# Kernel tuning notes

Measured on AMD Instinct MI355X. Metric: run time of the kernel, lower is better.

Reference implementation:

```python
import math
import jax, jax.numpy as jnp
from jax import lax

D_MODEL = 1024
BATCH = 4
SEQ = 4096
DEPTH = 2

GRID_W = 64
CTX_LEN = 256
HEAD_DIM = 64
ATTN_SCALE = HEAD_DIM ** -0.5
Q_BLOCK = 128
ROPE_BASE = 10000.0
ROPE_AXIS_DIM = HEAD_DIM // 2
ROPE_PAIRS_PER_AXIS = ROPE_AXIS_DIM // 2
EPS = 1e-6

POOL_WINDOWS = (2, 4, 8, 16)
POOL_GROUPS = len(POOL_WINDOWS)
POOL_WIDTH = D_MODEL // 2
POOL_GROUP_DIM = POOL_WIDTH // POOL_GROUPS

DIFF_HEADS = D_MODEL // 256
DIFF_WIDTH = DIFF_HEADS * 2 * HEAD_DIM

GQA_HEADS = D_MODEL // 128
GQA_KV_HEADS = GQA_HEADS // 4
GQA_GROUP = GQA_HEADS // GQA_KV_HEADS
GQA_WIDTH = GQA_HEADS * HEAD_DIM
GQA_KV_WIDTH = GQA_KV_HEADS * HEAD_DIM

N_BRANCH = 3
D_FF = 4 * D_MODEL

Q_SIDE_SPLITS = (POOL_WIDTH, POOL_WIDTH + DIFF_WIDTH, POOL_WIDTH + DIFF_WIDTH + GQA_WIDTH)
KV_OFF = POOL_WIDTH + DIFF_WIDTH + GQA_WIDTH + N_BRANCH * D_MODEL
KV_SPLITS = (DIFF_WIDTH, 2 * DIFF_WIDTH, 2 * DIFF_WIDTH + GQA_KV_WIDTH)
IN_WIDTH = KV_OFF + 2 * DIFF_WIDTH + 2 * GQA_KV_WIDTH


def _rms_norm(x, g):
    xf = x.astype(jnp.float32)
    y = xf * lax.rsqrt(jnp.mean(xf * xf, axis=-1, keepdims=True) + EPS)
    return (y * g.astype(jnp.float32)).astype(x.dtype)


def _modulate(h, shift, scale):
    return h * (1 + scale) + shift


def _rope_tables(rows):
    row = jnp.repeat(jnp.arange(rows), GRID_W).astype(jnp.float32)
    col = jnp.tile(jnp.arange(GRID_W), rows).astype(jnp.float32)
    inv = 1.0 / (ROPE_BASE ** (jnp.arange(ROPE_PAIRS_PER_AXIS, dtype=jnp.float32) * 2.0 / ROPE_AXIS_DIM))
    ang = jnp.concatenate([row[:, None] * inv, col[:, None] * inv], axis=-1)
    return jnp.cos(ang), jnp.sin(ang)


def _rope(x, cos, sin):
    xf = x.astype(jnp.float32).reshape(x.shape[:-1] + (HEAD_DIM // 2, 2))
    x0, x1 = xf[..., 0], xf[..., 1]
    out = jnp.stack([x0 * cos - x1 * sin, x0 * sin + x1 * cos], axis=-1)
    return out.reshape(x.shape).astype(x.dtype)


def _heads(x, n):
    b, l, w = x.shape
    return x.reshape(b, l, n, w // n).transpose(0, 2, 1, 3)


def _merge_heads(o):
    b, h, l, d = o.shape
    return o.transpose(0, 2, 1, 3).reshape(b, l, h * d)


def _probs(s):
    return jax.nn.softmax(s.astype(jnp.float32) * ATTN_SCALE, axis=-1)


def _sweep_query_blocks(block_fn, queries):
    n = queries[0].shape[-2]
    nb = n // Q_BLOCK

    def split(q):
        q = q.reshape(q.shape[:-2] + (nb, Q_BLOCK, q.shape[-1]))
        return jnp.moveaxis(q, -3, 0)

    out = lax.map(lambda blk: block_fn(*blk), tuple(split(q) for q in queries))
    out = jnp.moveaxis(out, 0, -3)
    return out.reshape(out.shape[:-3] + (n, out.shape[-1]))


def _pool_mixer(z, w_grp, scale):
    b, l, _ = z.shape
    zg = z.reshape(b, l, POOL_GROUPS, POOL_GROUP_DIM)
    zf = zg.astype(jnp.float32)
    cs = jnp.concatenate([jnp.zeros((b, 1, POOL_GROUPS, POOL_GROUP_DIM), jnp.float32),
                          jnp.cumsum(zf, axis=1)], axis=1)
    t = jnp.arange(l)
    means = []
    for g, w in enumerate(POOL_WINDOWS):
        lo = jnp.clip(t - w // 2, 0, l)
        hi = jnp.clip(t + w // 2, 0, l)
        cnt = (hi - lo).astype(jnp.float32)[None, :, None]
        means.append((cs[:, hi, g] - cs[:, lo, g]) / cnt)
    pooled = (jnp.stack(means, axis=2) - zf).astype(z.dtype)
    mixed = jnp.einsum('blgc,gcd->blgd', pooled, w_grp)
    return mixed.reshape(b, l, POOL_WIDTH) * scale


def _diff_lambda(lq1, lk1, lq2, lk2, lam_init):
    def e(a, b):
        return jnp.exp(jnp.sum(a.astype(jnp.float32) * b.astype(jnp.float32)))
    return e(lq1, lk1) - e(lq2, lk2) + lam_init


def _diff_attention(q1, q2, k1, k2, v, lam, sub_gain, lam_init):
    def block(a, b):
        p = (_probs(jnp.einsum('bhqd,bhkd->bhqk', a, k1))
             - lam * _probs(jnp.einsum('bhqd,bhkd->bhqk', b, k2)))
        return jnp.einsum('bhqk,bhkd->bhqd', p.astype(v.dtype), v)

    o = _sweep_query_blocks(block, (q1, q2))
    o = _rms_norm(o, sub_gain) * (1.0 - lam_init)
    return _merge_heads(o)


def _gq_attention(q, k, v):
    b, h, l, d = q.shape
    qg = q.reshape(b, GQA_KV_HEADS, GQA_GROUP, l, d)

    def block(a):
        p = _probs(jnp.einsum('bhgqd,bhkd->bhgqk', a, k))
        return jnp.einsum('bhgqk,bhkd->bhgqd', p.astype(v.dtype), v)

    o = _sweep_query_blocks(block, (qg,))
    return _merge_heads(o.reshape(b, h, l, d))


def _kv_heads(kv_part, k_gain, cos, sin):
    dk, dv, gk, gv = jnp.split(kv_part, KV_SPLITS, axis=-1)
    dk = _heads(dk, DIFF_HEADS)
    k1, k2 = dk[..., :HEAD_DIM], dk[..., HEAD_DIM:]
    dv = _heads(dv, DIFF_HEADS)
    gk = _rms_norm(_heads(gk, GQA_KV_HEADS), k_gain)
    gv = _heads(gv, GQA_KV_HEADS)
    if cos is not None:
        k1, k2, gk = _rope(k1, cos, sin), _rope(k2, cos, sin), _rope(gk, cos, sin)
    return (k1, k2, dv, gk, gv)


def _mix(q_part, keys, lp, lam, lam_init, cos, sin):
    pool_in, dq, gq, gates = jnp.split(q_part, Q_SIDE_SPLITS, axis=-1)
    k1, k2, dv, gk, gv = keys
    dq = _heads(dq, DIFF_HEADS)
    q1, q2 = dq[..., :HEAD_DIM], dq[..., HEAD_DIM:]
    gq = _rms_norm(_heads(gq, GQA_HEADS), lp['gqa_q_norm'])
    if cos is not None:
        q1, q2, gq = _rope(q1, cos, sin), _rope(q2, cos, sin), _rope(gq, cos, sin)
    pool_out = _pool_mixer(pool_in, lp['w_pool_grp'], lp['pool_scale'])
    diff_out = _diff_attention(q1, q2, k1, k2, dv, lam, lp['diff_subln'], lam_init)
    gqa_out = _gq_attention(gq, gk, gv)
    b, l, _ = gates.shape
    g = jax.nn.sigmoid(gates.reshape(b, l, N_BRANCH, D_MODEL))
    merged = (g[:, :, 0] * (pool_out @ lp['w_pool_out'])
              + g[:, :, 1] * (diff_out @ lp['w_diff_out'])
              + g[:, :, 2] * (gqa_out @ lp['w_gqa_out']))
    return merged @ lp['w_o']


def _mlp(h, w1, w2):
    return jnp.square(jax.nn.relu(h @ w1)) @ w2


def _layer(x, ctx, c, c_ctx, lp, lam_init, cos, sin, update_ctx):
    sh_a, sc_a, gt_a, sh_f, sc_f, gt_f = jnp.split(
        (jax.nn.silu(c) @ lp['w_mod'] + lp['b_mod'])[:, None, :], 6, axis=-1)
    csh_a, csc_a, cgt_a, csh_f, csc_f, cgt_f = jnp.split(
        jax.nn.silu(c_ctx) @ lp['w_mod'] + lp['b_mod'], 6, axis=-1)
    lam = _diff_lambda(lp['lambda_q1'], lp['lambda_k1'], lp['lambda_q2'], lp['lambda_k2'], lam_init)

    h_lat = _modulate(_rms_norm(x, lp['g_pre_mix']), sh_a, sc_a)
    h_ctx = _modulate(_rms_norm(ctx, lp['g_pre_mix']), csh_a, csc_a)

    p_lat = h_lat @ lp['w_in']
    p_ctx = h_ctx @ lp['w_in'] if update_ctx else h_ctx @ lp['w_in'][:, KV_OFF:]
    ctx_kv = _kv_heads(p_ctx[..., -(IN_WIDTH - KV_OFF):], lp['gqa_k_norm'], None, None)
    lat_kv = _kv_heads(p_lat[..., KV_OFF:], lp['gqa_k_norm'], cos, sin)
    keys = tuple(jnp.concatenate([kc, kl], axis=2) for kc, kl in zip(ctx_kv, lat_kv))

    y_lat = _mix(p_lat[..., :KV_OFF], keys, lp, lam, lam_init, cos, sin)
    x = x + gt_a * _rms_norm(y_lat, lp['g_post_mix'])
    hf = _modulate(_rms_norm(x, lp['g_pre_ffn']), sh_f, sc_f)
    x = x + gt_f * _rms_norm(_mlp(hf, lp['w_ff1'], lp['w_ff2']), lp['g_post_ffn'])

    if update_ctx:
        y_ctx = _mix(p_ctx[..., :KV_OFF], ctx_kv, lp, lam, lam_init, None, None)
        ctx = ctx + cgt_a * _rms_norm(y_ctx, lp['g_post_mix'])
        hc = _modulate(_rms_norm(ctx, lp['g_pre_ffn']), csh_f, csc_f)
        ctx = ctx + cgt_f * _rms_norm(_mlp(hc, lp['w_ff1'], lp['w_ff2']), lp['g_post_ffn'])
    return x, ctx


def setup_inputs(seed: int = 0) -> dict:
    key = jax.random.key(seed)
    ks = jax.random.split(key, 32)

    def nrm(k, shape, scale):
        return jax.random.normal(k, shape, jnp.float32) * scale

    def gain(k, shape):
        return 1.0 + 0.02 * jax.random.normal(k, shape, jnp.float32)

    return {
        'x': nrm(ks[0], (BATCH, SEQ, D_MODEL), 1.0),
        'c': nrm(ks[1], (BATCH, D_MODEL), 1.0),
        'ctx': nrm(ks[2], (BATCH, CTX_LEN, D_MODEL), 1.0),
        'c_ctx': nrm(ks[3], (D_MODEL,), 1.0),
        'w_mod': nrm(ks[4], (DEPTH, D_MODEL, 6 * D_MODEL), D_MODEL ** -0.5),
        'b_mod': nrm(ks[5], (DEPTH, 6 * D_MODEL), 0.01),
        'g_pre_mix': gain(ks[6], (DEPTH, D_MODEL)),
        'g_post_mix': gain(ks[7], (DEPTH, D_MODEL)),
        'g_pre_ffn': gain(ks[8], (DEPTH, D_MODEL)),
        'g_post_ffn': gain(ks[9], (DEPTH, D_MODEL)),
        'w_in': nrm(ks[10], (DEPTH, D_MODEL, IN_WIDTH), D_MODEL ** -0.5),
        'w_pool_grp': nrm(ks[11], (DEPTH, POOL_GROUPS, POOL_GROUP_DIM, POOL_GROUP_DIM), POOL_GROUP_DIM ** -0.5),
        'pool_scale': gain(ks[12], (DEPTH, POOL_WIDTH)),
        'lambda_q1': nrm(ks[13], (DEPTH, HEAD_DIM), 0.1),
        'lambda_k1': nrm(ks[14], (DEPTH, HEAD_DIM), 0.1),
        'lambda_q2': nrm(ks[15], (DEPTH, HEAD_DIM), 0.1),
        'lambda_k2': nrm(ks[16], (DEPTH, HEAD_DIM), 0.1),
        'diff_subln': gain(ks[17], (DEPTH, 2 * HEAD_DIM)),
        'gqa_q_norm': gain(ks[18], (DEPTH, HEAD_DIM)),
# ... rest of the reference not shown
```

## Files before the change

kernel.hip:

```cpp
#include <hip/hip_runtime.h>
#include <hip/hip_cooperative_groups.h>
#include <cstdio>
#include <cstdint>

namespace pg8 {
#define PG8_LAS __attribute__((address_space(3)))
typedef unsigned short bf16_t;
typedef short bf16x8 __attribute__((ext_vector_type(8)));
typedef float f32x4 __attribute__((ext_vector_type(4)));
typedef unsigned u32x4 __attribute__((ext_vector_type(4)));
constexpr int BM = 256, BK = 64, HALF = 128, HTB = HALF * BK * 2  , STAGE_BYTES = 8 * HTB, NXCD = 8, WGM = 8;

__host__ __device__ __forceinline__ int lds_byte(int r, int c) { const int st = (r >> 4) * 2 + (c >> 5), rr = r & 15, cc = c & 31, ob = rr * 64 + cc * 2; return st * 1024 + (ob ^ (((ob >> 9) & 1) << 5)); }
__host__ __device__ __forceinline__ void stage_rc(int b, int& R, int& C) { const int st = b / 1024, sb = b % 1024, swz = sb ^ (((sb >> 9) & 1) << 5); R = (st >> 1) * 16 + swz / 64; C = (st & 1) * 32 + (swz % 64) / 2; }
__host__ __device__ __forceinline__ int perm32(int rho) { const int n = rho >> 4, i = rho & 15; return 8 * (i >> 2) + 4 * n + (i & 3); }

struct Unit { const char* A; const char* B; int lda, ldb, nt, pm, pn, seg; };
struct Gemm { const bf16_t* A; const bf16_t* Bt; int M, N, K; };

struct StaticOrder {
    int nM, nN, nwg, G, c;
    __host__ __device__ void init(int M, int N, int G_, int c_) { nM = M / BM; nN = N / BM; nwg = nM * nN; G = G_; c = c_; }
    __host__ __device__ bool next(int i, Unit& u) const {
        const long L = (long)i * G + c; if (L >= nwg) return false;
        int wgid = (int)L; { const int q = nwg / NXCD, r = nwg % NXCD, xcd = wgid % NXCD, off = wgid / NXCD; wgid = (xcd < r ? xcd * (q + 1) : r * (q + 1) + (xcd - r) * q) + off; }
        const int nig = WGM * nN, gid = wgid / nig, fm = gid * WGM, gsz = (nM - fm) < WGM ? (nM - fm) : WGM;
        u.pm = fm + ((wgid % nig) % gsz); u.pn = (wgid % nig) / gsz; return true;
    }
    __device__ __forceinline__ void a_ready(const Unit&) const {}
    __device__ __forceinline__ void done(const Unit&) const {}
};

__device__ __forceinline__ unsigned cvt_pk_bf16(float lo, float hi) { unsigned r; asm volatile("v_cvt_pk_bf16_f32 %0, %1, %2" : "=v"(r) : "v"(lo), "v"(hi)); return r; }
typedef float f32x2 __attribute__((ext_vector_type(2)));
template <class Epi, class Sched, bool ALIGN_EPI = false, bool SP2 = false>
__device__ __forceinline__ void gemm_phase(PG8_LAS unsigned char* lds, const Sched& S, const Epi& E) {
    int tid_l = threadIdx.x; asm volatile("" : "+v"(tid_l)); const int tid = tid_l, wid = __builtin_amdgcn_readfirstlane(tid >> 6), lane = tid & 63, wr = wid >> 2, wc = wid & 3, fr = lane & 15, fq = lane >> 4;
    unsigned rA[2], rB[2], c2[2];
#pragma unroll
    for (int i = 0; i < 2; ++i) { int R, C; stage_rc(tid * 16 + i * 8192, R, C); const int Rb = Epi::PERM ? ((R & ~31) + perm32(R & 31)) : R;
        rA[i] = (unsigned)R; rB[i] = (unsigned)Rb; c2[i] = (unsigned)C * 2u; }
    const size_t kstep = (size_t)(BK * 2);
    const unsigned ldsw = (unsigned)wid * 1024u;
    const int aoff = lds_byte(wr * 64 + fr, fq * 8), boff = lds_byte(wc * 32 + fr, fq * 8);
#define PG8_SA(b, h) (((b) * 2 + (h)) * HTB)
#define PG8_SB(b, h) ((4 + (b) * 2 + (h)) * HTB)
#define PG8_STAGE(bufoff, gbase, voff) do { _Pragma("unroll") for (int _i = 0; _i < 2; ++_i) \
        __builtin_amdgcn_global_load_lds((const unsigned*)((const char*)(gbase) + (voff)[_i]), (PG8_LAS unsigned*)(lds + (bufoff) + ldsw + _i * 8192), 16, 0, 0); } while (0)
#define PG8_LDA(dst, b, h) do { _Pragma("unroll") for (int m = 0; m < 4; ++m) _Pragma("unroll") for (int k = 0; k < 2; ++k) dst[m][k] = *(const PG8_LAS bf16x8*)(lds + PG8_SA(b, h) + aoff + m * 2048 + k * 1024); } while (0)
#define PG8_LDB(dst, b, h) do { _Pragma("unroll") for (int n = 0; n < 2; ++n) _Pragma("unroll") for (int k = 0; k < 2; ++k) dst[n][k] = *(const PG8_LAS bf16x8*)(lds + PG8_SB(b, h) + boff + n * 2048 + k * 1024); } while (0)
#define PG8_MMA(ai, bj, At, Bt) do { __builtin_amdgcn_s_setprio(1); _Pragma("unroll") for (int m = 0; m < 4; ++m) _Pragma("unroll") for (int n = 0; n < 2; ++n) _Pragma("unroll") for (int k = 0; k < 2; ++k) \
        acc[ai][bj][m][n] = __builtin_amdgcn_mfma_f32_16x16x32_bf16(Bt[n][k], At[m][k], acc[ai][bj][m][n], 0, 0, 0); __builtin_amdgcn_s_setprio(0); } while (0)
#define PG8_WAIT_V(n) asm volatile("s_waitcnt vmcnt(" #n ")" ::: "memory")
#define PG8_WAIT_L(n) asm volatile("s_waitcnt lgkmcnt(" #n ")" ::: "memory")
#define PG8_BAR __builtin_amdgcn_s_barrier()
#define PG8_SCHED __builtin_amdgcn_sched_barrier(0)
    Unit cur, nxt; int ui = 0;
    if (!S.next(0, cur)) return;
    f32x4 acc[2][2][4][2];
#pragma unroll
    for (int a = 0; a < 2; ++a)
#pragma unroll
        for (int b = 0; b < 2; ++b)
#pragma unroll
            for (int m = 0; m < 4; ++m)
#pragma unroll
                for (int n = 0; n < 2; ++n) acc[a][b][m][n] = (f32x4){0.f, 0.f, 0.f, 0.f};
    bf16x8 At[4][2], B0[2][2], B1[2][2];
    unsigned voA_c[2], voB_c[2], voA_n[2], voB_n[2]; size_t hA_c, hB_c, hA_n, hB_n; int nt_c;
#define PG8_UPARAMS(u, vA, vB, hA, hB) do { _Pragma("unroll") for (int _i = 0; _i < 2; ++_i) { vA[_i] = rA[_i] * (unsigned)(u).lda + c2[_i]; vB[_i] = rB[_i] * (unsigned)(u).ldb + c2[_i]; } hA = (size_t)HALF * (u).lda; hB = (size_t)HALF * (u).ldb; } while (0)
    PG8_UPARAMS(cur, voA_c, voB_c, hA_c, hB_c); nt_c = cur.nt;
    const char* cA = cur.A; const char* cB = cur.B;
    S.a_ready(cur);
    if constexpr (SP2) {
        PG8_STAGE(PG8_SB(0, 0), cB, voB_c); PG8_STAGE(PG8_SB(0, 1), cB + hB_c, voB_c); PG8_STAGE(PG8_SA(0, 0), cA, voA_c); PG8_STAGE(PG8_SA(0, 1), cA + hA_c, voA_c);
        if (wr == 1) PG8_BAR;
// ... 446 lines not shown
            else { base = vg; pitch = 128; coff = 0; kvmap = true; }
#pragma unroll
            for (int ai = 0; ai < 2; ++ai)
#pragma unroll
                for (int mh = 0; mh < 4; mh += 2) {
                    const int rowa = u.pm * 256 + ai * 128 + wr * 64 + mh * 16 + fr, rowb = rowa + 16;
                    f32x4 ta0 = {1.f, 0.f, 1.f, 0.f}, ta1 = ta0, tb0 = ta0, tb1 = ta0;
                    if (dorope) { const int p0 = (cw & 63) >> 1, j0 = p0 & 15, ta = rowa & 4095, tb = rowb & 4095, posa = p0 < 16 ? (ta >> 6) : (ta & 63), posb = p0 < 16 ? (tb >> 6) : (tb & 63);
                        const f32x4* pa = (const f32x4*)(rope + (posa * 16 + j0) * 2); const f32x4* pb = (const f32x4*)(rope + (posb * 16 + j0) * 2);
                        ta0 = pa[0]; ta1 = pa[1]; tb0 = pb[0]; tb1 = pb[1]; }
#pragma unroll
                    for (int h2 = 0; h2 < 2; ++h2) {
                        const int m = mh + h2, row = h2 ? rowb : rowa;
                        const f32x4 t0 = h2 ? tb0 : ta0, t1 = h2 ? tb1 : ta1;
                        const int drow = kvmap ? kvrow_of(row) : row;
                        float v[8];
#pragma unroll
                        for (int i = 0; i < 4; ++i) { v[i] = acc[ai][bj][m][0][i]; v[4 + i] = acc[ai][bj][m][1][i]; }
                        if (dorope) { float o[8];
                            o[0] = v[0] * t0[0] - v[1] * t0[1]; o[1] = v[0] * t0[1] + v[1] * t0[0];
                            o[2] = v[2] * t0[2] - v[3] * t0[3]; o[3] = v[2] * t0[3] + v[3] * t0[2];
                            o[4] = v[4] * t1[0] - v[5] * t1[1]; o[5] = v[4] * t1[1] + v[5] * t1[0];
                            o[6] = v[6] * t1[2] - v[7] * t1[3]; o[7] = v[6] * t1[3] + v[7] * t1[2];
#pragma unroll
                            for (int i = 0; i < 8; ++i) v[i] = o[i]; }
#pragma unroll
                        for (int i = 0; i < 8; ++i) v[i] *= sc;
                        pg8::u32x4 w; w.x = pg8::cvt_pk_bf16(v[0], v[1]); w.y = pg8::cvt_pk_bf16(v[2], v[3]); w.z = pg8::cvt_pk_bf16(v[4], v[5]); w.w = pg8::cvt_pk_bf16(v[6], v[7]);
                        *(pg8::u32x4*)(base + (size_t)drow * pitch + coff + cw) = w;
                    }
                }
        }
    }
};
struct SchedG {
    pg8::StaticOrder so; const char* A; const char* Bt; int ld, nt;
    __device__ __forceinline__ void init(const void* A_, const void* Bt_, int M, int N, int K, int G, int c) { so.init(M, N, G, c); A = (const char*)A_; Bt = (const char*)Bt_; ld = K * 2; nt = K / 64; }
    __device__ __forceinline__ bool next(int i, pg8::Unit& u) const { if (!so.next(i, u)) return false;
        u.A = A + (size_t)u.pm * 256 * ld; u.B = Bt + (size_t)u.pn * 256 * ld; u.lda = ld; u.ldb = ld; u.nt = nt; u.seg = 0; return true; }
    __device__ __forceinline__ void a_ready(const pg8::Unit&) const {}
    __device__ __forceinline__ void done(const pg8::Unit&) const {}
};
struct SchedP4 {
    pg8::StaticOrder so; const char* ws;
    __device__ __forceinline__ void init(const unsigned char* ws_, int M, int G, int c) { so.init(M, 1024, G, c); ws = (const char*)ws_; }
    __device__ __forceinline__ bool next(int i, pg8::Unit& u) const { const int job = i / 6, seg = i - job * 6, b = seg >> 1; if (!so.next(job, u)) return false;
        if ((seg & 1) == 0) { u.A = ws + WS_H + (size_t)u.pm * 256 * 2048; u.lda = 2048; u.B = ws + W_IN + (size_t)(N1 + b * 1024 + u.pn * 256) * 2048; u.ldb = 2048; u.nt = 16; }
        else { const size_t ao = b == 0 ? WS_POOLO : b == 1 ? WS_DIFFO : WS_GQAO, bo = b == 0 ? W_PO : b == 1 ? W_DO : W_GO;
            u.A = ws + ao + (size_t)u.pm * 256 * 1024; u.lda = 1024; u.B = ws + bo + (size_t)u.pn * 256 * 1024; u.ldb = 1024; u.nt = 8; }
        u.seg = seg; return true; }
    __device__ __forceinline__ void a_ready(const pg8::Unit&) const {}
    __device__ __forceinline__ void done(const pg8::Unit&) const {}
};
constexpr size_t WS_ZP = 244 * MiB;
struct SchedP8C {
    pg8::StaticOrder so; const char* ws; int G, c;
    __device__ __forceinline__ void init(const unsigned char* ws_, int G_, int c_) { so.init(ML, 1024, G_, c_); ws = (const char*)ws_; G = G_; c = c_; }
    __device__ __forceinline__ bool next(int i, pg8::Unit& u) const { const long L = (long)i * G + c;
        if (L < 256) { so.next(i, u); u.A = ws + WS_U + (size_t)u.pm * 256 * 8192; u.B = ws + W_2 + (size_t)u.pn * 256 * 8192; u.lda = 8192; u.ldb = 8192; u.nt = 64; u.seg = 0; return true; }
        if (L < 320) { const int p = (int)L - 256, kc = p & 3; u.pn = (p >> 2) & 3; u.pm = ML / 256 + (p >> 4);
            u.A = ws + WS_U + (size_t)u.pm * 256 * 8192 + kc * 2048; u.B = ws + W_2 + (size_t)u.pn * 256 * 8192 + kc * 2048; u.lda = 8192; u.ldb = 8192; u.nt = 16; u.seg = 1 + kc; return true; }
        return false; }
    __device__ __forceinline__ void a_ready(const pg8::Unit&) const {}
    __device__ __forceinline__ void done(const pg8::Unit&) const {}
};
struct EpiP4 {
    static constexpr bool PERM = true, AFTER_DRAIN = false;
    bf16_t* GO; float* ACC;
    __device__ __forceinline__ void operator()(const pg8::f32x4 (&acc)[2][2][4][2], const pg8::Unit& u, int wr, int wc, int fr, int fq) const {
        if ((u.seg & 1) == 0) { EpiAct<1> e{GO, 1024}; e(acc, u, wr, wc, fr, fq); }
        else { EpiBranch e{GO, ACC, u.seg >> 1}; e(acc, u, wr, wc, fr, fq); }
    }
};
struct EpiP8 {
    static constexpr bool PERM = true, AFTER_DRAIN = false;
    float* Z; float* ZP;
    __device__ __forceinline__ void operator()(const pg8::f32x4 (&acc)[2][2][4][2], const pg8::Unit& u, int wr, int wc, int fr, int fq) const {
        float* base = Z; pg8::Unit v = u;
        if (u.seg > 1) { base = ZP + (size_t)(u.seg - 2) * MC * 1024; v.pm = u.pm - ML / 256; }
        EpiF32 e{base, 1024}; e(acc, v, wr, wc, fr, fq);
    }
};
__device__ __forceinline__ void head_norm_fix(bf16_t* p, const float* gain, bool dorope, int t, float sc, const float* tab) {
    float ss = 0.f;
#pragma unroll
    for (int ch = 0; ch < 8; ++ch) { const v4u w = *(const v4u*)(p + ch * 8);
        const float a0 = bflo(w.x), a1 = bfhi(w.x), a2 = bflo(w.y), a3 = bfhi(w.y), a4 = bflo(w.z), a5 = bfhi(w.z), a6 = bflo(w.w), a7 = bfhi(w.w);
        ss += (a0 * a0 + a1 * a1) + (a2 * a2 + a3 * a3) + (a4 * a4 + a5 * a5) + (a6 * a6 + a7 * a7); }
    const float rstd = 1.0f / sqrtf(ss * (1.f / 64.f) + EPSN);
#pragma unroll
    for (int ch = 0; ch < 8; ++ch) { const v4u w = *(const v4u*)(p + ch * 8);
        float v[8] = {bflo(w.x), bfhi(w.x), bflo(w.y), bfhi(w.y), bflo(w.z), bfhi(w.z), bflo(w.w), bfhi(w.w)};
        const f32x4 g0 = *(const f32x4*)(gain + ch * 8), g1 = *(const f32x4*)(gain + ch * 8 + 4);
        v[0] *= rstd * g0[0]; v[1] *= rstd * g0[1]; v[2] *= rstd * g0[2]; v[3] *= rstd * g0[3];
        v[4] *= rstd * g1[0]; v[5] *= rstd * g1[1]; v[6] *= rstd * g1[2]; v[7] *= rstd * g1[3];
        if (dorope) rope8(v, tab, ch * 8, t);
        v4u o; o.x = pk2(v[0] * sc, v[1] * sc); o.y = pk2(v[2] * sc, v[3] * sc); o.z = pk2(v[4] * sc, v[5] * sc); o.w = pk2(v[6] * sc, v[7] * sc);
        *(v4u*)(p + ch * 8) = o; }
}

__device__ __forceinline__ void transpose_item(const float* W, int K, int N, bf16* WT, int k0, int n0, int drow0, LAS float* scr, int lane) {
#pragma unroll 8
    for (int i = 0; i < 32; ++i) { const int kk = 2 * i + (lane >> 5); scr[kk * 33 + (lane & 31)] = W[(size_t)(k0 + kk) * N + n0 + (lane & 31)]; }
    asm volatile("s_waitcnt lgkmcnt(0)" ::: "memory");
    const int c = lane & 7;
#pragma unroll
    for (int j = 0; j < 4; ++j) { const int n = (lane >> 3) + 8 * j; const LAS float* s = scr + (8 * c) * 33 + n;
        v4u o; o.x = pk2(s[0 * 33], s[1 * 33]); o.y = pk2(s[2 * 33], s[3 * 33]); o.z = pk2(s[4 * 33], s[5 * 33]); o.w = pk2(s[6 * 33], s[7 * 33]);
        *(v4u*)(WT + (size_t)(drow0 + n) * K + k0 + 8 * c) = o; }
    asm volatile("s_waitcnt lgkmcnt(0)" ::: "memory");
}
struct WPtrs { const float *w_in, *w_grp, *pscale, *w_po, *w_do, *w_go, *w_o, *w_1, *w_2; };
__device__ __forceinline__ void convert_weights(const WPtrs& p, int l, unsigned char* ws, LAS unsigned char* lds, int gw, int NGW, int wave, int lane, int gtid, int NTH) {
    LAS float* scr = (LAS float*)(lds + wave * 16384);
    constexpr int I_IN = (1024 / 64) * (5888 / 32), I_BR = (512 / 64) * (1024 / 32), I_O = (1024 / 64) * (1024 / 32), I_1 = (1024 / 64) * (4096 / 32), I_2 = (4096 / 64) * (1024 / 32);
    constexpr int NITEMS = I_IN + 3 * I_BR + I_O + I_1 + I_2;
    for (int it = gw; it < NITEMS; it += NGW) {
        int r = it;
        if (r < I_IN) { const int nblk = 5888 / 32, kb = r / nblk, nb = r % nblk, n0 = nb * 32;
            const int d0 = n0 < 1536 ? n0 : (n0 < 4608 ? n0 - 1536 + N1 : n0 - 4608 + 1536);
            transpose_item(p.w_in + (size_t)l * 1024 * 5888, 1024, 5888, (bf16*)(ws + W_IN), kb * 64, n0, d0, scr, lane); continue; } r -= I_IN;
        if (r < I_BR) { const int nblk = 1024 / 32, kb = r / nblk, nb = r % nblk;
            transpose_item(p.w_po + (size_t)l * 512 * 1024, 512, 1024, (bf16*)(ws + W_PO), kb * 64, nb * 32, nb * 32, scr, lane); continue; } r -= I_BR;
        if (r < I_BR) { const int nblk = 1024 / 32, kb = r / nblk, nb = r % nblk;
            transpose_item(p.w_do + (size_t)l * 512 * 1024, 512, 1024, (bf16*)(ws + W_DO), kb * 64, nb * 32, nb * 32, scr, lane); continue; } r -= I_BR;
        if (r < I_BR) { const int nblk = 1024 / 32, kb = r / nblk, nb = r % nblk;
            transpose_item(p.w_go + (size_t)l * 512 * 1024, 512, 1024, (bf16*)(ws + W_GO), kb * 64, nb * 32, nb * 32, scr, lane); continue; } r -= I_BR;
        if (r < I_O) { const int nblk = 1024 / 32, kb = r / nblk, nb = r % nblk;
            transpose_item(p.w_o + (size_t)l * 1024 * 1024, 1024, 1024, (bf16*)(ws + W_O), kb * 64, nb * 32, nb * 32, scr, lane); continue; } r -= I_O;
        if (r < I_1) { const int nblk = 4096 / 32, kb = r / nblk, nb = r % nblk;
            transpose_item(p.w_1 + (size_t)l * 1024 * 4096, 1024, 4096, (bf16*)(ws + W_1), kb * 64, nb * 32, nb * 32, scr, lane); continue; } r -= I_1;
        { const int nblk = 1024 / 32, kb = r / nblk, nb = r % nblk;
            transpose_item(p.w_2 + (size_t)l * 4096 * 1024, 4096, 1024, (bf16*)(ws + W_2), kb * 64, nb * 32, nb * 32, scr, lane); }
    }
    const float* wg = p.w_grp + (size_t)l * 4 * 128 * 128; const float* psc = p.pscale + l * 512;
    unsigned* PT = (unsigned*)(ws + W_POOL);
    for (int i = gtid; i < 512 * 256; i += NTH) { const int n = i >> 8, k = (i & 255) * 2, g = n >> 7; float v0 = 0.f, v1 = 0.f;
        if ((k >> 7) == g) { const float* q = wg + ((size_t)(g * 128 + (k & 127))) * 128 + (n & 127); const float s = psc[n]; v0 = q[0] * s; v1 = q[128] * s; }
        PT[i] = pk2(v0, v1); }
}
__device__ __forceinline__ void mod_gemv(const float* cvec, const float* cctx, const float* wmod, const float* bmod, float* modout, LAS unsigned char* lds, int tid, int lane, int wave, int bx) {
    LAS float* st = (LAS float*)lds;
    LAS float* red = (LAS float*)(lds + 32768);
    for (int i = tid; i < 5 * 1024; i += NTHR) { const int bb = i >> 10, k = i & 1023; const float v = bb < 4 ? cvec[bb * 1024 + k] : cctx[k]; st[i] = v / (1.f + expf(-v)); }
    __syncthreads();
    if (bx < 192) {
        const int l = bx / 96, n0 = (bx % 96) * 64;
        const float* w = wmod + (size_t)l * 1024 * NMOD + n0 + lane;
        float a0 = 0.f, a1 = 0.f, a2 = 0.f, a3 = 0.f, a4 = 0.f;
        const int k0 = wave * 128;
#pragma unroll 16
        for (int kk = 0; kk < 128; ++kk) { const float wv = w[(size_t)(k0 + kk) * NMOD]; const int k = k0 + kk;
            a0 += st[k] * wv; a1 += st[1024 + k] * wv; a2 += st[2048 + k] * wv; a3 += st[3072 + k] * wv; a4 += st[4096 + k] * wv; }
        red[(wave * 5 + 0) * 64 + lane] = a0; red[(wave * 5 + 1) * 64 + lane] = a1; red[(wave * 5 + 2) * 64 + lane] = a2; red[(wave * 5 + 3) * 64 + lane] = a3; red[(wave * 5 + 4) * 64 + lane] = a4;
        __syncthreads();
        if (tid < 320) { const int bb = tid >> 6; float s = bmod[l * NMOD + n0 + lane];
#pragma unroll
            for (int w8 = 0; w8 < 8; ++w8) s += red[(w8 * 5 + bb) * 64 + lane];
            modout[(l * 5 + bb) * NMOD + n0 + lane] = s; }
    }
    __syncthreads();
}
__device__ __forceinline__ void norm_phase(int M, const float* xs_lat, const float* xs_ctx, float* xd_lat, float* xd_ctx, const float* z, const float* zp, const float* modl, int gtc, const float* gpost,
                                           bf16* hdst, const float* gnext, const float* modn, int shc, int scc, int gw, int NGW, int lane) {
    for (int m = gw; m < M; m += NGW) {
        const bool lat = m < ML; const int bb = lat ? (m >> 12) : 4;
        const float* xs = lat ? xs_lat + (size_t)m * 1024 : xs_ctx + (size_t)(m - ML) * 1024;
        f32x4 v[4];
#pragma unroll
        for (int j = 0; j < 4; ++j) v[j] = *(const f32x4*)(xs + 4 * lane + 256 * j);
        float* xd = lat ? xd_lat + (size_t)m * 1024 : xd_ctx + (size_t)(m - ML) * 1024;
        if (!z) {
#pragma unroll
            for (int j = 0; j < 4; ++j) *(f32x4*)(xd + 4 * lane + 256 * j) = v[j];
        } else {
            f32x4 zz[4]; float ss = 0.f;
#pragma unroll
            for (int j = 0; j < 4; ++j) { zz[j] = *(const f32x4*)(z + (size_t)m * 1024 + 4 * lane + 256 * j);
                if (zp && !lat) {
#pragma unroll
                    for (int kc = 0; kc < 3; ++kc) zz[j] += *(const f32x4*)(zp + ((size_t)kc * MC + (m - ML)) * 1024 + 4 * lane + 256 * j); }
                ss += (zz[j][0] * zz[j][0] + zz[j][1] * zz[j][1]) + (zz[j][2] * zz[j][2] + zz[j][3] * zz[j][3]); }
            const float rz = 1.0f / sqrtf(wave_sum(ss) * (1.f / 1024.f) + EPSN);
            const float* gt = modl + bb * NMOD + gtc * 1024;
#pragma unroll
            for (int j = 0; j < 4; ++j) { const int c = 4 * lane + 256 * j; const f32x4 g4 = *(const f32x4*)(gpost + c), t4 = *(const f32x4*)(gt + c);
                v[j] = v[j] + t4 * ((zz[j] * rz) * g4); *(f32x4*)(xd + c) = v[j]; }
        }
        if (hdst) {
            float ss = 0.f;
#pragma unroll
            for (int j = 0; j < 4; ++j) ss += (v[j][0] * v[j][0] + v[j][1] * v[j][1]) + (v[j][2] * v[j][2] + v[j][3] * v[j][3]);
            const float rx = 1.0f / sqrtf(wave_sum(ss) * (1.f / 1024.f) + EPSN);
            const float* sh = modn + bb * NMOD + shc * 1024; const float* sc = modn + bb * NMOD + scc * 1024;
#pragma unroll
            for (int j = 0; j < 4; ++j) { const int c = 4 * lane + 256 * j; const f32x4 g4 = *(const f32x4*)(gnext + c), s4 = *(const f32x4*)(sc + c), h4 = *(const f32x4*)(sh + c);
                const f32x4 o = ((v[j] * rx) * g4) * (s4 + 1.0f) + h4;
                v2u w; w.x = pk2(o[0], o[1]); w.y = pk2(o[2], o[3]); *(v2u*)(hdst + (size_t)m * 1024 + c) = w; }
        }
    }
}
__device__ __forceinline__ void pool_phase(int M, const bf16* zin, bf16* pooled, int gtid, int NTH) {
    for (int it = gtid; it < M * 64; it += NTH) {
        const int m = it >> 6, ch = it & 63, g = ch >> 4, w2 = 1 << g;
        int t, l;
        if (m < ML) { t = m & 4095; l = SEQL; } else { t = (m - ML) & 255; l = CTXL; }
        const int base = m - t, lo = max(t - w2, 0), hi = min(t + w2, l);
        v4u w[16];
#pragma unroll
        for (int dj = 0; dj < 16; ++dj) { const int j = t + dj - 8; const int jj = min(max(j, lo), hi - 1);
            w[dj] = *(const v4u*)(zin + (size_t)(base + jj) * 512 + ch * 8); }
        float s[8];
#pragma unroll
        for (int i = 0; i < 8; ++i) s[i] = 0.f;
#pragma unroll
        for (int dj = 0; dj < 16; ++dj) { const int j = t + dj - 8; const float k = (j >= lo && j < hi) ? 1.0f : 0.0f;
            s[0] += k * bflo(w[dj].x); s[1] += k * bfhi(w[dj].x); s[2] += k * bflo(w[dj].y); s[3] += k * bfhi(w[dj].y);
            s[4] += k * bflo(w[dj].z); s[5] += k * bfhi(w[dj].z); s[6] += k * bflo(w[dj].w); s[7] += k * bfhi(w[dj].w); }
        const float inv = 1.0f / (float)(hi - lo);
        const v4u ws_ = w[8];
        v4u o; o.x = pk2(s[0] * inv - bflo(ws_.x), s[1] * inv - bfhi(ws_.x)); o.y = pk2(s[2] * inv - bflo(ws_.y), s[3] * inv - bfhi(ws_.y));
        o.z = pk2(s[4] * inv - bflo(ws_.z), s[5] * inv - bfhi(ws_.z)); o.w = pk2(s[6] * inv - bflo(ws_.w), s[7] * inv - bfhi(ws_.w));
        *(v4u*)(pooled + (size_t)m * 512 + ch * 8) = o;
    }
}
__device__ __forceinline__ void diff_combine_phase(int M, const bf16* od, bf16* diffo, const float* subln, float lam, float lam_init, int gtid, int NTH) {
    for (int it = gtid; it < M * 64; it += NTH) {
        const int l16 = it & 15, hd = (it >> 4) & 3, m = it >> 6;
        const bf16* p1 = od + (size_t)m * 1024 + hd * 256 + l16 * 8;
        const v4u a = *(const v4u*)p1, b = *(const v4u*)(p1 + 128);
        float d[8];
        d[0] = bflo(a.x) - lam * bflo(b.x); d[1] = bfhi(a.x) - lam * bfhi(b.x); d[2] = bflo(a.y) - lam * bflo(b.y); d[3] = bfhi(a.y) - lam * bfhi(b.y);
        d[4] = bflo(a.z) - lam * bflo(b.z); d[5] = bfhi(a.z) - lam * bfhi(b.z); d[6] = bflo(a.w) - lam * bflo(b.w); d[7] = bfhi(a.w) - lam * bfhi(b.w);
        float ss = 0.f;
// ... 87 lines not shown

__global__ void __launch_bounds__(NTHR, 2) mk_fwd(Args a) {
    extern __shared__ __attribute__((aligned(16))) unsigned char lds_raw[];
    cg::grid_group grid = cg::this_grid();
    LAS unsigned char* lds = (LAS unsigned char*)lds_raw;
    unsigned char* ws = a.ws;
#define GSYNC_CG() do { asm volatile("s_waitcnt vmcnt(0) lgkmcnt(0)" ::: "memory"); grid.sync(); asm volatile("" ::: "memory"); } while (0)
#define GSYNC() do { XcdBarrier b_; b_.bar = (unsigned*)(ws + WS_BAR); b_.x = xb_xcc_id(); b_.st = (volatile LAS unsigned*)(lds + LDS_BARST); xcd_barrier(b_); asm volatile("" ::: "memory"); } while (0)
#ifndef REP_P1
#define REP_P1 1
#endif
#ifndef REP_P2
#define REP_P2 1
#endif
#ifndef REP_P3
#define REP_P3 1
#endif
#ifndef REP_P4
#define REP_P4 1
#endif
#ifndef REP_P5
#define REP_P5 1
#endif
#ifndef REP_P7
#define REP_P7 1
#endif
#ifndef REP_P8
#define REP_P8 1
#endif
#ifndef EXTRA_SYNCS
#define EXTRA_SYNCS 0
#endif
#define REPEAT(n) _Pragma("unroll 1") for (int rep_ = 0; rep_ < (n); ++rep_)
    for (int u = threadIdx.x; u < (LDS_BYTES - LDS_CTL) / 4; u += NTHR) ((LAS unsigned*)(lds + LDS_CTL))[u] = 0u;
    if (blockIdx.x == 0) for (int i = threadIdx.x; i < XCD_BAR_WORDS; i += NTHR) ((unsigned*)(ws + WS_BAR))[i] = 0u;
    __syncthreads();

    {
        FRESH_IDS(I);
        if (I.bx == 0 && I.tid == 0) {
            const float** tab = (const float**)(ws + WS_PTR);
#pragma unroll
            for (int i = 0; i < 26; ++i) tab[i] = a.in[i];
            tab[26] = a.out;
        }
        mod_gemv(a.in[1], a.in[3], a.in[4], a.in[5], (float*)(ws + WS_MOD), lds, I.tid, I.lane, I.wave, I.bx);
        WPtrs wp{a.in[10], a.in[11], a.in[12], a.in[20], a.in[21], a.in[22], a.in[23], a.in[24], a.in[25]};
        convert_weights(wp, 0, ws, lds, I.gw, I.NGW, I.wave, I.lane, I.gtid, I.NTH);
        if (I.bx == I.G - 1) { float* ropet = (float*)(ws + WS_ROPE);
            for (int i = I.tid; i < 1024; i += NTHR) { const int pos = i >> 4, j = i & 15; const float inv = 1.0f / powf(10000.0f, (float)j * 2.0f / 32.0f); const float ang = (float)pos * inv;
                ropet[2 * i] = cosf(ang); ropet[2 * i + 1] = sinf(ang); } }
    }
    GSYNC_CG();
    (void)xcd_barrier_post((unsigned*)(ws + WS_BAR), (volatile LAS unsigned*)(lds + LDS_BARST));
    for (int e_ = 0; e_ < EXTRA_SYNCS; ++e_) GSYNC();
    {
        FRESH_IDS(I);
        float* modv = (float*)(ws + WS_MOD);
        norm_phase(MA, PTAB(0), PTAB(2), (float*)PTAB(26), (float*)(ws + WS_CTX), nullptr, nullptr, nullptr, 0, nullptr, (bf16*)(ws + WS_H), PTAB(6), modv, 0, 1, I.gw, I.NGW, I.lane);
    }
    GSYNC();

#pragma unroll 1
    for (int l = 0; l < 2; ++l) {
        REPEAT(REP_P1) {
        {
            FRESH_IDS(I);
            const float* ropet = (const float*)(ws + WS_ROPE);
            SchedG S; S.init(ws + WS_H, ws + W_IN, MA, N1, 1024, I.G, I.bx);
            EpiIn E{ws};
            pg8::gemm_phase<EpiIn, SchedG, true, true>(lds, S, E);
        }
        {
            asm volatile("s_waitcnt vmcnt(0)" ::: "memory"); __syncthreads(); __builtin_amdgcn_fence(__ATOMIC_ACQUIRE, "agent"); asm volatile("s_waitcnt vmcnt(0)" ::: "memory");
            FRESH_IDS(I);
            const float* ropet = (const float*)(ws + WS_ROPE);
            const float* kn = PTAB(19) + l * 64;
            pg8::StaticOrder S; S.init(MA, N1, I.G, I.bx);
            pg8::Unit u;
            for (int i = 0; S.next(i, u); ++i) {
                const bool latent = u.pm < (ML / 256);
                if (u.pn == 10) {
                    const int hh = I.tid & 1, rl = I.tid >> 1, row = u.pm * 256 + rl;
                    head_norm_fix((bf16_t*)(ws + WS_KG) + (size_t)kvrow_of(row) * 128 + hh * 64, kn, latent, row & 4095, 1.0f, ropet);
                }
            }
        }
        GSYNC();
        }
        REPEAT(REP_P2) {
        {
            FRESH_IDS(I);
            const bool last = (l == 1); const int M2 = last ? ML : MA;
            pool_phase(M2, (const bf16*)(ws + WS_POOLIN), (bf16*)(ws + WS_POOLED), I.gtid, I.NTH);
            const int total = 1536 + (last ? 0 : 96);
            for (int i = 0;; ++i) {
                const int L = i * I.G + I.vcu; if (L >= total) break;
                int b, r, m0, NT;
                if (L < 1536) { const int qb = L & 15, pair = L >> 4; b = pair / 24; r = pair % 24; m0 = b * SEQL + qb * 256; NT = LKV / 64; }
                else { const int L2 = L - 1536; b = L2 / 24; r = L2 % 24; m0 = ML + b * CTXL; NT = CTXL / 64; }
                const attn_body::bf16 *Q, *K, *V; attn_body::bf16* O; int pq, pk, pv, po; const float* qgain = nullptr; int qt0 = -1;
                if (r < 16) { const int hd = r >> 2, qs = (r >> 1) & 1, vh = r & 1;
                    Q = (const attn_body::bf16*)(ws + WS_QD) + (size_t)m0 * 512 + hd * 128 + qs * 64; pq = 512;
                    K = (const attn_body::bf16*)(ws + WS_KD) + (size_t)(b * LKV) * 512 + hd * 128 + qs * 64; pk = 512;
                    V = (const attn_body::bf16*)(ws + WS_VD) + (size_t)(b * LKV) * 512 + hd * 128 + vh * 64; pv = 512;
                    O = (attn_body::bf16*)(ws + WS_OD) + (size_t)m0 * 1024 + hd * 256 + qs * 128 + vh * 64; po = 1024; }
                else { const int h = r - 16;
                    Q = (const attn_body::bf16*)(ws + WS_QG) + (size_t)m0 * 512 + h * 64; pq = 512;
                    K = (const attn_body::bf16*)(ws + WS_KG) + (size_t)(b * LKV) * 128 + (h >> 2) * 64; pk = 128;
                    V = (const attn_body::bf16*)(ws + WS_VG) + (size_t)(b * LKV) * 128 + (h >> 2) * 64; pv = 128;
                    O = (attn_body::bf16*)(ws + WS_GQAO) + (size_t)m0 * 512 + h * 64; po = 512; qgain = PTAB(18) + l * 64; qt0 = (L < 1536) ? (m0 & 4095) : -1; }
#ifndef NO_ATTN
                attn_body::attn_unit<8>(Q, pq, K, pk, V, pv, O, po, NT, (char*)lds_raw, qgain, (const float*)(ws + WS_ROPE), qt0);
#endif
            }
        }
        GSYNC();
        }
        REPEAT(REP_P3) {
        {
            FRESH_IDS(I);
            const bool last = (l == 1); const int M2 = last ? ML : MA; const float lam_init = last ? 0.35550906759f : 0.2f;
            const float *lq1 = PTAB(13) + l * 64, *lk1 = PTAB(14) + l * 64, *lq2 = PTAB(15) + l * 64, *lk2 = PTAB(16) + l * 64;
            float d1 = 0.f, d2 = 0.f;
            for (int i = 0; i < 64; ++i) { d1 += lq1[i] * lk1[i]; d2 += lq2[i] * lk2[i]; }
            const float lam = expf(d1) - expf(d2) + lam_init;
            diff_combine_phase(M2, (const bf16*)(ws + WS_OD), (bf16*)(ws + WS_DIFFO), PTAB(17) + l * 128, lam, lam_init, I.gtid, I.NTH);
            SchedG S; S.init(ws + WS_POOLED, ws + W_POOL, M2, 512, 512, I.G, I.bx);
            EpiAct<0> E{(bf16_t*)(ws + WS_POOLO), 512};
            pg8::gemm_phase<EpiAct<0>, SchedG, true, true>(lds, S, E);
        }
        GSYNC();
        }
        REPEAT(REP_P4) {
        { FRESH_IDS(I); const int M2 = (l == 1) ? ML : MA;
          SchedP4 S; S.init(ws, M2, I.G, I.bx);
          EpiP4 E{(bf16_t*)(ws + WS_MERGED), (float*)(ws + WS_ACC)};
          pg8::gemm_phase<EpiP4, SchedP4, true, true>(lds, S, E); }
        GSYNC();
        }
        REPEAT(REP_P5) {
        {
            FRESH_IDS(I); const int M2 = (l == 1) ? ML : MA;
            SchedG S; S.init(ws + WS_MERGED, ws + W_O, M2, 1024, 1024, I.G, I.bx);
            EpiF32 E{(float*)(ws + WS_Y), 1024};
            pg8::gemm_phase<EpiF32, SchedG, true, true>(lds, S, E);
        }
        GSYNC();
        }
        {
            FRESH_IDS(I); const int M2 = (l == 1) ? ML : MA;
            const float* modl = (const float*)(ws + WS_MOD) + l * 5 * NMOD; float* outp = (float*)PTAB(26); float* ctxx = (float*)(ws + WS_CTX);
            norm_phase(M2, outp, ctxx, outp, ctxx, (const float*)(ws + WS_Y), nullptr, modl, 2, PTAB(7) + l * 1024, (bf16*)(ws + WS_HF), PTAB(8) + l * 1024, modl, 3, 4, I.gw, I.NGW, I.lane);
        }
        GSYNC();
        REPEAT(REP_P7) {
        {
            FRESH_IDS(I); const int M2 = (l == 1) ? ML : MA;
            SchedG S; S.init(ws + WS_HF, ws + W_1, M2, DFF, 1024, I.G, I.bx);
            EpiAct<2> E{(bf16_t*)(ws + WS_U), DFF};
            pg8::gemm_phase<EpiAct<2>, SchedG, true, true>(lds, S, E);
        }
        GSYNC();
        }
        REPEAT(REP_P8) {
        {
            FRESH_IDS(I);
            EpiP8 E{(float*)(ws + WS_Z), (float*)(ws + WS_ZP)};
            if (l == 0) { SchedP8C S; S.init(ws, I.G, I.bx); pg8::gemm_phase<EpiP8, SchedP8C, true, true>(lds, S, E); }
            else { SchedG S; S.init(ws + WS_U, ws + W_2, ML, 1024, DFF, I.G, I.bx); pg8::gemm_phase<EpiP8, SchedG, true, true>(lds, S, E); }
        }
        GSYNC();
        }
        {
            FRESH_IDS(I);
            const float* modl = (const float*)(ws + WS_MOD) + l * 5 * NMOD; float* outp = (float*)PTAB(26); float* ctxx = (float*)(ws + WS_CTX);
            if (l == 0) {
                WPtrs wp{PTAB(10), PTAB(11), PTAB(12), PTAB(20), PTAB(21), PTAB(22), PTAB(23), PTAB(24), PTAB(25)};
                convert_weights(wp, 1, ws, lds, I.gw, I.NGW, I.wave, I.lane, I.gtid, I.NTH);
                norm_phase(MA, outp, ctxx, outp, ctxx, (const float*)(ws + WS_Z), (const float*)(ws + WS_ZP), modl, 5, PTAB(9) + l * 1024, (bf16*)(ws + WS_H), PTAB(6) + 1024, modl + 5 * NMOD, 0, 1, I.gw, I.NGW, I.lane);
            } else {
                norm_phase(ML, outp, ctxx, outp, ctxx, (const float*)(ws + WS_Z), nullptr, modl, 5, PTAB(9) + l * 1024, nullptr, nullptr, nullptr, 0, 0, I.gw, I.NGW, I.lane);
            }
        }
        if (l == 0) GSYNC();
    }
#undef GSYNC
}

extern "C" void kernel_launch(void* const* d_in, const int* in_sizes, int n_in, void* d_out, int out_size, void* d_ws, size_t ws_size, hipStream_t stream) {
    static int grid = 0;
    if (grid == 0) {
        if (n_in != 26 || out_size != ML * DMODEL || ws_size < WS_TOTAL) { fprintf(stderr, "kernel_launch: unexpected shapes (n_in %d out %d ws %zu)\n", n_in, out_size, ws_size); grid = -1; return; }
        int dev = 0, cus = 0, per_cu = 0;
        if (hipGetDevice(&dev) != hipSuccess || hipDeviceGetAttribute(&cus, hipDeviceAttributeMultiprocessorCount, dev) != hipSuccess) { grid = -1; return; }
        if (hipFuncSetAttribute((const void*)mk_fwd, hipFuncAttributeMaxDynamicSharedMemorySize, LDS_BYTES) != hipSuccess) { fprintf(stderr, "kernel_launch: hipFuncSetAttribute failed\n"); grid = -1; return; }
        if (hipOccupancyMaxActiveBlocksPerMultiprocessor(&per_cu, (const void*)mk_fwd, NTHR, LDS_BYTES) != hipSuccess || per_cu < 1) per_cu = 1;
        (void)hipGetLastError();
        grid = cus * per_cu;
    }
    if (grid < 0) return;
    Args a{};
    for (int i = 0; i < 26; ++i) a.in[i] = (const float*)d_in[i];
    a.out = (float*)d_out; a.ws = (unsigned char*)d_ws;
    void* args[] = {&a};
    hipError_t e = hipLaunchCooperativeKernel((const void*)mk_fwd, dim3(grid), dim3(NTHR), args, LDS_BYTES, stream);
    if (e != hipSuccess) fprintf(stderr, "kernel_launch: cooperative launch failed: %s (grid %d)\n", hipGetErrorString(e), grid);
}
```

Before: 2.859 ms.

## Split context-token tiles of gate/branch and output-projection GEMMs for layer-0 load balance

```diff
diff --git a/kernel.hip b/kernel.hip
--- a/kernel.hip
+++ b/kernel.hip
@@ -20,8 +20,8 @@
 
 struct StaticOrder {
     int nM, nN, nwg, G, c;
-    __host__ __device__ void init(int M, int N, int G_, int c_) { nM = M / BM; nN = N / BM; nwg = nM * nN; G = G_; c = c_; }
-    __host__ __device__ bool next(int i, Unit& u) const {
+    __host__ __device__ __forceinline__ void init(int M, int N, int G_, int c_) { nM = M / BM; nN = N / BM; nwg = nM * nN; G = G_; c = c_; }
+    __host__ __device__ __forceinline__ bool next(int i, Unit& u) const {
         const long L = (long)i * G + c; if (L >= nwg) return false;
         int wgid = (int)L; { const int q = nwg / NXCD, r = nwg % NXCD, xcd = wgid % NXCD, off = wgid / NXCD; wgid = (xcd < r ? xcd * (q + 1) : r * (q + 1) + (xcd - r) * q) + off; }
         const int nig = WGM * nN, gid = wgid / nig, fm = gid * WGM, gsz = (nM - fm) < WGM ? (nM - fm) : WGM;
@@ -574,6 +574,59 @@
     __device__ __forceinline__ void a_ready(const pg8::Unit&) const {}
     __device__ __forceinline__ void done(const pg8::Unit&) const {}
 };
+constexpr size_t WS_GC = 244 * MiB, WS_MP = 252 * MiB, WS_YP = 244 * MiB;
+struct SchedP4C {
+    pg8::StaticOrder so; const char* ws; int G, c, nl;
+    __device__ __forceinline__ void init(const unsigned char* ws_, int G_, int c_) { so.init(ML, 1024, G_, c_); ws = (const char*)ws_; G = G_; c = c_; nl = c_ < 256 ? (256 - c_ + G_ - 1) / G_ : 0; }
+    __device__ __forceinline__ bool next(int i, pg8::Unit& u) const {
+        if (i < 6 * nl) { const int job = i / 6, seg = i - job * 6, b = seg >> 1; so.next(job, u);
+            if ((seg & 1) == 0) { u.A = ws + WS_H + (size_t)u.pm * 256 * 2048; u.lda = 2048; u.B = ws + W_IN + (size_t)(N1 + b * 1024 + u.pn * 256) * 2048; u.ldb = 2048; u.nt = 16; }
+            else { const size_t ao = b == 0 ? WS_POOLO : b == 1 ? WS_DIFFO : WS_GQAO, bo = b == 0 ? W_PO : b == 1 ? W_DO : W_GO;
+                u.A = ws + ao + (size_t)u.pm * 256 * 1024; u.lda = 1024; u.B = ws + bo + (size_t)u.pn * 256 * 1024; u.ldb = 1024; u.nt = 8; }
+            u.seg = seg; return true; }
+        const int i2 = i - 6 * nl, s = i2 >> 1, part = i2 & 1; const long p = (long)s * G + c; if (p >= 48) return false;
+        const int tc = (int)p / 3, b = (int)p - tc * 3; u.pm = ML / 256 + (tc >> 2); u.pn = tc & 3;
+        if (part == 0) { u.A = ws + WS_H + (size_t)u.pm * 256 * 2048; u.lda = 2048; u.B = ws + W_IN + (size_t)(N1 + b * 1024 + u.pn * 256) * 2048; u.ldb = 2048; u.nt = 16; u.seg = 8 + b; }
+        else { const size_t ao = b == 0 ? WS_POOLO : b == 1 ? WS_DIFFO : WS_GQAO, bo = b == 0 ? W_PO : b == 1 ? W_DO : W_GO;
+            u.A = ws + ao + (size_t)u.pm * 256 * 1024; u.lda = 1024; u.B = ws + bo + (size_t)u.pn * 256 * 1024; u.ldb = 1024; u.nt = 8; u.seg = 12 + b; }
+        return true; }
+    __device__ __forceinline__ void a_ready(const pg8::Unit&) const {}
+    __device__ __forceinline__ void done(const pg8::Unit&) const {}
+};
+struct SchedP5C {
+    pg8::StaticOrder so; const char* ws; int G, c;
+    __device__ __forceinline__ void init(const unsigned char* ws_, int G_, int c_) { so.init(ML, 1024, G_, c_); ws = (const char*)ws_; G = G_; c = c_; }
+    __device__ __forceinline__ bool next(int i, pg8::Unit& u) const { const long L = (long)i * G + c;
+        if (L < 256) { so.next(i, u); u.A = ws + WS_MERGED + (size_t)u.pm * 256 * 2048; u.B = ws + W_O + (size_t)u.pn * 256 * 2048; u.lda = 2048; u.ldb = 2048; u.nt = 16; u.seg = 0; return true; }
+        if (L < 304) { const int p = (int)L - 256, tc = p / 3, b = p - tc * 3; u.pm = ML / 256 + (tc >> 2); u.pn = tc & 3;
+            const size_t mp = b == 0 ? WS_MERGED + (size_t)ML * 2048 : WS_MP + (size_t)(b - 1) * 2 * MiB;
+            u.A = ws + mp + (size_t)(tc >> 2) * 256 * 2048; u.B = ws + W_O + (size_t)u.pn * 256 * 2048; u.lda = 2048; u.ldb = 2048; u.nt = 16; u.seg = 1 + b; return true; }
+        return false; }
+    __device__ __forceinline__ void a_ready(const pg8::Unit&) const {}
+    __device__ __forceinline__ void done(const pg8::Unit&) const {}
+};
+struct EpiGateMul {
+    static constexpr bool PERM = true, AFTER_DRAIN = false;
+    const bf16_t* Gp; bf16_t* O;
+    __device__ __forceinline__ void operator()(const pg8::f32x4 (&acc)[2][2][4][2], const pg8::Unit& u, int wr, int wc, int fr, int fq) const {
+        const int row0 = u.pm * 256 + wr * 64 + fr, col0 = u.pn * 256 + wc * 32 + 8 * fq;
+#pragma unroll
+        for (int ai = 0; ai < 2; ++ai)
+#pragma unroll
+            for (int bj = 0; bj < 2; ++bj)
+#pragma unroll
+                for (int mh = 0; mh < 4; mh += 2) {
+                    const size_t ia = (size_t)(row0 + ai * 128 + mh * 16) * 1024 + col0 + bj * 128, ib = ia + (size_t)16 * 1024;
+                    const pg8::u32x4 ga = *(const pg8::u32x4*)(Gp + ia), gb = *(const pg8::u32x4*)(Gp + ib);
+                    { pg8::f32x4 v0 = acc[ai][bj][mh][0], v1 = acc[ai][bj][mh][1]; pg8::u32x4 w;
+                      w.x = pg8::cvt_pk_bf16(v0[0] * bflo(ga.x), v0[1] * bfhi(ga.x)); w.y = pg8::cvt_pk_bf16(v0[2] * bflo(ga.y), v0[3] * bfhi(ga.y));
+                      w.z = pg8::cvt_pk_bf16(v1[0] * bflo(ga.z), v1[1] * bfhi(ga.z)); w.w = pg8::cvt_pk_bf16(v1[2] * bflo(ga.w), v1[3] * bfhi(ga.w)); *(pg8::u32x4*)(O + ia) = w; }
+                    { pg8::f32x4 v0 = acc[ai][bj][mh + 1][0], v1 = acc[ai][bj][mh + 1][1]; pg8::u32x4 w;
+                      w.x = pg8::cvt_pk_bf16(v0[0] * bflo(gb.x), v0[1] * bfhi(gb.x)); w.y = pg8::cvt_pk_bf16(v0[2] * bflo(gb.y), v0[3] * bfhi(gb.y));
+                      w.z = pg8::cvt_pk_bf16(v1[0] * bflo(gb.z), v1[1] * bfhi(gb.z)); w.w = pg8::cvt_pk_bf16(v1[2] * bflo(gb.w), v1[3] * bfhi(gb.w)); *(pg8::u32x4*)(O + ib) = w; }
+                }
+    }
+};
 constexpr size_t WS_ZP = 244 * MiB;
 struct SchedP8C {
     pg8::StaticOrder so; const char* ws; int G, c;
@@ -588,10 +641,26 @@
 };
 struct EpiP4 {
     static constexpr bool PERM = true, AFTER_DRAIN = false;
-    bf16_t* GO; float* ACC;
+    bf16_t* GO; float* ACC; unsigned char* ws;
     __device__ __forceinline__ void operator()(const pg8::f32x4 (&acc)[2][2][4][2], const pg8::Unit& u, int wr, int wc, int fr, int fq) const {
-        if ((u.seg & 1) == 0) { EpiAct<1> e{GO, 1024}; e(acc, u, wr, wc, fr, fq); }
-        else { EpiBranch e{GO, ACC, u.seg >> 1}; e(acc, u, wr, wc, fr, fq); }
+        if (u.seg < 6) {
+            if ((u.seg & 1) == 0) { EpiAct<1> e{GO, 1024}; e(acc, u, wr, wc, fr, fq); }
+            else { EpiBranch e{GO, ACC, u.seg >> 1}; e(acc, u, wr, wc, fr, fq); }
+        } else {
+            pg8::Unit v = u; v.pm = u.pm - ML / 256; const int b = u.seg & 3;
+            bf16_t* gc = (bf16_t*)(ws + WS_GC + (size_t)b * 2 * MiB);
+            if (u.seg < 12) { EpiAct<1> e{gc, 1024}; e(acc, v, wr, wc, fr, fq); }
+            else { bf16_t* mp = b == 0 ? GO + (size_t)ML * 1024 : (bf16_t*)(ws + WS_MP + (size_t)(b - 1) * 2 * MiB); EpiGateMul e{gc, mp}; e(acc, v, wr, wc, fr, fq); }
+        }
+    }
+};
+struct EpiP5 {
+    static constexpr bool PERM = true, AFTER_DRAIN = false;
+    float* Y; float* YP;
+    __device__ __forceinline__ void operator()(const pg8::f32x4 (&acc)[2][2][4][2], const pg8::Unit& u, int wr, int wc, int fr, int fq) const {
+        float* base = Y; pg8::Unit v = u;
+        if (u.seg > 1) { base = YP + (size_t)(u.seg - 2) * MC * 1024; v.pm = u.pm - ML / 256; }
+        EpiF32 e{base, 1024}; e(acc, v, wr, wc, fr, fq);
     }
 };
 struct EpiP8 {
@@ -683,7 +752,7 @@
     }
     __syncthreads();
 }
-__device__ __forceinline__ void norm_phase(int M, const float* xs_lat, const float* xs_ctx, float* xd_lat, float* xd_ctx, const float* z, const float* zp, const float* modl, int gtc, const float* gpost,
+__device__ __forceinline__ void norm_phase(int M, const float* xs_lat, const float* xs_ctx, float* xd_lat, float* xd_ctx, const float* z, const float* zp, int nzp, const float* modl, int gtc, const float* gpost,
                                            bf16* hdst, const float* gnext, const float* modn, int shc, int scc, int gw, int NGW, int lane) {
     for (int m = gw; m < M; m += NGW) {
         const bool lat = m < ML; const int bb = lat ? (m >> 12) : 4;
@@ -701,7 +770,7 @@
             for (int j = 0; j < 4; ++j) { zz[j] = *(const f32x4*)(z + (size_t)m * 1024 + 4 * lane + 256 * j);
                 if (zp && !lat) {
 #pragma unroll
-                    for (int kc = 0; kc < 3; ++kc) zz[j] += *(const f32x4*)(zp + ((size_t)kc * MC + (m - ML)) * 1024 + 4 * lane + 256 * j); }
+                    for (int kc = 0; kc < 3; ++kc) if (kc < nzp) zz[j] += *(const f32x4*)(zp + ((size_t)kc * MC + (m - ML)) * 1024 + 4 * lane + 256 * j); }
                 ss += (zz[j][0] * zz[j][0] + zz[j][1] * zz[j][1]) + (zz[j][2] * zz[j][2] + zz[j][3] * zz[j][3]); }
             const float rz = 1.0f / sqrtf(wave_sum(ss) * (1.f / 1024.f) + EPSN);
             const float* gt = modl + bb * NMOD + gtc * 1024;
@@ -895,12 +964,15 @@
                 ropet[2 * i] = cosf(ang); ropet[2 * i + 1] = sinf(ang); } }
     }
     GSYNC_CG();
+#ifdef EXTRA_CG
+    for (int e_ = 0; e_ < EXTRA_CG; ++e_) GSYNC_CG();
+#endif
     (void)xcd_barrier_post((unsigned*)(ws + WS_BAR), (volatile LAS unsigned*)(lds + LDS_BARST));
     for (int e_ = 0; e_ < EXTRA_SYNCS; ++e_) GSYNC();
     {
         FRESH_IDS(I);
         float* modv = (float*)(ws + WS_MOD);
-        norm_phase(MA, PTAB(0), PTAB(2), (float*)PTAB(26), (float*)(ws + WS_CTX), nullptr, nullptr, nullptr, 0, nullptr, (bf16*)(ws + WS_H), PTAB(6), modv, 0, 1, I.gw, I.NGW, I.lane);
+        norm_phase(MA, PTAB(0), PTAB(2), (float*)PTAB(26), (float*)(ws + WS_CTX), nullptr, nullptr, 0, nullptr, 0, nullptr, (bf16*)(ws + WS_H), PTAB(6), modv, 0, 1, I.gw, I.NGW, I.lane);
     }
     GSYNC();
 
@@ -977,24 +1049,24 @@
         }
         REPEAT(REP_P4) {
         { FRESH_IDS(I); const int M2 = (l == 1) ? ML : MA;
-          SchedP4 S; S.init(ws, M2, I.G, I.bx);
-          EpiP4 E{(bf16_t*)(ws + WS_MERGED), (float*)(ws + WS_ACC)};
-          pg8::gemm_phase<EpiP4, SchedP4, true, true>(lds, S, E); }
+          EpiP4 E{(bf16_t*)(ws + WS_MERGED), (float*)(ws + WS_ACC), ws};
+          if (l == 0) { SchedP4C S; S.init(ws, I.G, I.bx); pg8::gemm_phase<EpiP4, SchedP4C, true, true>(lds, S, E); }
+          else { SchedP4 S; S.init(ws, M2, I.G, I.bx); pg8::gemm_phase<EpiP4, SchedP4, true, true>(lds, S, E); } }
         GSYNC();
         }
         REPEAT(REP_P5) {
         {
             FRESH_IDS(I); const int M2 = (l == 1) ? ML : MA;
-            SchedG S; S.init(ws + WS_MERGED, ws + W_O, M2, 1024, 1024, I.G, I.bx);
-            EpiF32 E{(float*)(ws + WS_Y), 1024};
-            pg8::gemm_phase<EpiF32, SchedG, true, true>(lds, S, E);
+            EpiP5 E{(float*)(ws + WS_Y), (float*)(ws + WS_YP)};
+            if (l == 0) { SchedP5C S; S.init(ws, I.G, I.bx); pg8::gemm_phase<EpiP5, SchedP5C, true, true>(lds, S, E); }
+            else { SchedG S; S.init(ws + WS_MERGED, ws + W_O, M2, 1024, 1024, I.G, I.bx); pg8::gemm_phase<EpiP5, SchedG, true, true>(lds, S, E); }
         }
         GSYNC();
         }
         {
             FRESH_IDS(I); const int M2 = (l == 1) ? ML : MA;
             const float* modl = (const float*)(ws + WS_MOD) + l * 5 * NMOD; float* outp = (float*)PTAB(26); float* ctxx = (float*)(ws + WS_CTX);
-            norm_phase(M2, outp, ctxx, outp, ctxx, (const float*)(ws + WS_Y), nullptr, modl, 2, PTAB(7) + l * 1024, (bf16*)(ws + WS_HF), PTAB(8) + l * 1024, modl, 3, 4, I.gw, I.NGW, I.lane);
+            norm_phase(M2, outp, ctxx, outp, ctxx, (const float*)(ws + WS_Y), l == 0 ? (const float*)(ws + WS_YP) : nullptr, 2, modl, 2, PTAB(7) + l * 1024, (bf16*)(ws + WS_HF), PTAB(8) + l * 1024, modl, 3, 4, I.gw, I.NGW, I.lane);
         }
         GSYNC();
         REPEAT(REP_P7) {
@@ -1021,9 +1093,9 @@
             if (l == 0) {
                 WPtrs wp{PTAB(10), PTAB(11), PTAB(12), PTAB(20), PTAB(21), PTAB(22), PTAB(23), PTAB(24), PTAB(25)};
                 convert_weights(wp, 1, ws, lds, I.gw, I.NGW, I.wave, I.lane, I.gtid, I.NTH);
-                norm_phase(MA, outp, ctxx, outp, ctxx, (const float*)(ws + WS_Z), (const float*)(ws + WS_ZP), modl, 5, PTAB(9) + l * 1024, (bf16*)(ws + WS_H), PTAB(6) + 1024, modl + 5 * NMOD, 0, 1, I.gw, I.NGW, I.lane);
+                norm_phase(MA, outp, ctxx, outp, ctxx, (const float*)(ws + WS_Z), (const float*)(ws + WS_ZP), 3, modl, 5, PTAB(9) + l * 1024, (bf16*)(ws + WS_H), PTAB(6) + 1024, modl + 5 * NMOD, 0, 1, I.gw, I.NGW, I.lane);
             } else {
-                norm_phase(ML, outp, ctxx, outp, ctxx, (const float*)(ws + WS_Z), nullptr, modl, 5, PTAB(9) + l * 1024, nullptr, nullptr, nullptr, 0, 0, I.gw, I.NGW, I.lane);
+                norm_phase(ML, outp, ctxx, outp, ctxx, (const float*)(ws + WS_Z), nullptr, 0, modl, 5, PTAB(9) + l * 1024, nullptr, nullptr, nullptr, 0, 0, I.gw, I.NGW, I.lane);
             }
         }
         if (l == 0) GSYNC();
```

Result: faster. 2.763 ms (-3.4%).
